# Optimization experiments

Measured on AMD Instinct MI355X. Metric: run time of the kernel, lower is better.

Reference implementation:

```python
import math
import jax, jax.numpy as jnp
from jax import lax
import numpy as np

D_MODEL = 1024
BATCH = 4
SEQ = 8192
DEPTH = 2
DEC_BATCH = 128
DEC_SEQ = 8
PAST_LEN = 16384

N_META = 16
EPS = 1e-6
POOL_GROUPS = 4
POOL_GROUP_DIM = D_MODEL // 8
POOL_WIDTH = POOL_GROUPS * POOL_GROUP_DIM
POOL_WINDOWS = (2, 4, 8, 16)
POOL_BUF = max(POOL_WINDOWS) - 1
DN_HEADS = 4
DN_DK = 128
DN_DV = 128
DN_QK = DN_HEADS * DN_DK
DN_VW = DN_HEADS * DN_DV
CONV_W = 4
CONV_CH = 2 * DN_QK + DN_VW
DN_CHUNK = 64
SWA_HEADS = 8
SWA_KV_HEADS = 2
SWA_GROUP = SWA_HEADS // SWA_KV_HEADS
SWA_HD = 64
SWA_WIDTH = SWA_HEADS * SWA_HD
SWA_KV_WIDTH = SWA_KV_HEADS * SWA_HD
SWA_WINDOW = 128
SWA_BLOCK = 128
ROPE_THETA = 10000.0
D_FF = 4 * D_MODEL
IN_SPLITS = (POOL_WIDTH, DN_QK, DN_QK, DN_VW, DN_VW, DN_HEADS, DN_HEADS,
             SWA_WIDTH, SWA_KV_WIDTH, SWA_KV_WIDTH, D_MODEL, D_MODEL, D_MODEL)
D_IN = sum(IN_SPLITS)


def rmsnorm(x, w):
    xf = x.astype(jnp.float32)
    y = xf * lax.rsqrt(jnp.mean(xf * xf, axis=-1, keepdims=True) + EPS)
    return (y * w.astype(jnp.float32)).astype(x.dtype)


def l2norm(x):
    xf = x.astype(jnp.float32)
    return (xf * lax.rsqrt(jnp.sum(xf * xf, axis=-1, keepdims=True) + EPS)).astype(x.dtype)


def rope(x, pos):
    half = x.shape[-1] // 2
    inv = ROPE_THETA ** (-jnp.arange(half, dtype=jnp.float32) / half)
    ang = pos.astype(jnp.float32)[:, None] * inv[None, :]
    cos = jnp.cos(ang)[None, :, None, :]
    sin = jnp.sin(ang)[None, :, None, :]
    xf = x.astype(jnp.float32)
    x1, x2 = xf[..., :half], xf[..., half:]
    return jnp.concatenate([x1 * cos - x2 * sin, x2 * cos + x1 * sin], axis=-1).astype(x.dtype)


def pool_mix(u, buf, pos0, w_pool, s_pool):
    B, T, _ = u.shape
    ext = jnp.concatenate([buf.astype(u.dtype), u], axis=1).astype(jnp.float32)
    c = jnp.cumsum(jnp.pad(ext, ((0, 0), (1, 0), (0, 0))), axis=1)
    end = c[:, POOL_BUF + 1:]
    pos = pos0 + jnp.arange(T)
    means = []
    for g, w in enumerate(POOL_WINDOWS):
        sl = slice(g * POOL_GROUP_DIM, (g + 1) * POOL_GROUP_DIM)
        start = c[:, POOL_BUF + 1 - w:POOL_BUF + 1 - w + T, sl]
        cnt = jnp.minimum(w, pos + 1).astype(jnp.float32)[None, :, None]
        means.append((end[..., sl] - start) / cnt)
    d = (jnp.concatenate(means, axis=-1) - ext[:, POOL_BUF:]).astype(u.dtype)
    d = d.reshape(B, T, POOL_GROUPS, POOL_GROUP_DIM)
    y = jnp.einsum('btgc,gcd->btgd', d, w_pool).reshape(B, T, POOL_WIDTH)
    return y * s_pool, ext[:, -POOL_BUF:].astype(u.dtype)


def short_conv(u, buf, w_conv):
    T = u.shape[1]
    ext = jnp.concatenate([buf.astype(u.dtype), u], axis=1)
    y = ext[:, 0:T] * w_conv[0]
    for j in range(1, CONV_W):
        y = y + ext[:, j:j + T] * w_conv[j]
    return jax.nn.silu(y), ext[:, T:]


def gated_delta(q, k, v, g, beta, S0, chunk):
    B, T, H, _ = q.shape
    DV = v.shape[-1]
    N = T // chunk
    f32 = jnp.float32

    def blk(x):
        return x.astype(f32).reshape(B, N, chunk, H, -1).transpose(1, 0, 3, 2, 4)

    qc, kc, vc = blk(q), blk(k), blk(v)
    gc = g.astype(f32).reshape(B, N, chunk, H).transpose(1, 0, 3, 2)
    bc = beta.astype(f32).reshape(B, N, chunk, H).transpose(1, 0, 3, 2)
    G = jnp.cumsum(gc, axis=-1)
    tri = jnp.tril(jnp.ones((chunk, chunk), bool))
    strict = jnp.tril(jnp.ones((chunk, chunk), bool), -1)
    decay = jnp.exp(jnp.where(tri, G[..., :, None] - G[..., None, :], -jnp.inf))
    kk = jnp.einsum('nbhid,nbhjd->nbhij', kc, kc)
    M = jnp.where(strict, kk * decay * bc[..., :, None], 0.0)
    eye = jnp.eye(chunk, dtype=f32)
    Tinv = lax.linalg.triangular_solve(eye + M, jnp.broadcast_to(eye, M.shape),
                                       left_side=True, lower=True, unit_diagonal=True)
    u = Tinv @ (vc * bc[..., None])
    w = Tinv @ (kc * (bc * jnp.exp(G))[..., None])
    qk = jnp.einsum('nbhid,nbhjd->nbhij', qc, kc) * decay
    qg = qc * jnp.exp(G)[..., None]
    kg = kc * jnp.exp(G[..., -1:] - G)[..., None]
    gl = jnp.exp(G[..., -1])

    def step(S, xs):
        qk_i, qg_i, kg_i, u_i, w_i, gl_i = xs
        dlt = u_i - w_i @ S
        o = qg_i @ S + qk_i @ dlt
        S = S * gl_i[..., None, None] + jnp.swapaxes(kg_i, -1, -2) @ dlt
        return S, o

    S, o = lax.scan(step, S0.astype(f32), (qk, qg, kg, u, w, gl))
    o = o.transpose(1, 0, 3, 2, 4).reshape(B, T, H, DV)
    return o.astype(v.dtype), S


def deltanet(q, k, v, z, b, a, conv_buf, S0, conv_w, a_log, dt_bias, onorm_w, segments):
    B, T, _ = q.shape
    qkv, conv_new = short_conv(jnp.concatenate([q, k, v], axis=-1), conv_buf, conv_w)
    q, k, v = jnp.split(qkv, [DN_QK, 2 * DN_QK], axis=-1)
    q = l2norm(q.reshape(B, T, DN_HEADS, DN_DK)) * (DN_DK ** -0.5)
    k = l2norm(k.reshape(B, T, DN_HEADS, DN_DK))
    v = v.reshape(B, T, DN_HEADS, DN_DV)
    beta = jax.nn.sigmoid(b.astype(jnp.float32))
    g = -jnp.exp(a_log.astype(jnp.float32)) * jax.nn.softplus(a.astype(jnp.float32) + dt_bias.astype(jnp.float32))
    S = S0
    outs = []
    start = 0
    for length, chunk in segments:
        sl = slice(start, start + length)
        o, S = gated_delta(q[:, sl], k[:, sl], v[:, sl], g[:, sl], beta[:, sl], S, chunk)
        outs.append(o)
        start += length
    o = jnp.concatenate(outs, axis=1)
    o = rmsnorm(o, onorm_w) * jax.nn.silu(z.reshape(B, T, DN_HEADS, DN_DV))
    return o.reshape(B, T, DN_VW), conv_new, S.astype(S0.dtype)


def sink_probs(s, mask, sink):
    s = jnp.where(mask, s, -jnp.inf)
    m = jnp.maximum(jnp.max(s, axis=-1, keepdims=True), sink)
    e = jnp.exp(s - m)
    return e / (jnp.sum(e, axis=-1, keepdims=True) + jnp.exp(sink - m))


def swa_prompt(q, k, v, sinks):
    B, L = q.shape[:2]
    P = (-L) % SWA_BLOCK
    nb = (L + P) // SWA_BLOCK
    f32 = jnp.float32
    qb = jnp.pad(q, ((0, 0), (P, 0), (0, 0), (0, 0))).reshape(B, nb, SWA_BLOCK, SWA_KV_HEADS, SWA_GROUP, SWA_HD)
    kp = jnp.pad(k, ((0, 0), (P + SWA_BLOCK, 0), (0, 0), (0, 0))).reshape(B, nb + 1, SWA_BLOCK, SWA_KV_HEADS, SWA_HD)
    vp = jnp.pad(v, ((0, 0), (P + SWA_BLOCK, 0), (0, 0), (0, 0))).reshape(B, nb + 1, SWA_BLOCK, SWA_KV_HEADS, SWA_HD)
    kw = jnp.concatenate([kp[:, :-1], kp[:, 1:]], axis=2)
    vw = jnp.concatenate([vp[:, :-1], vp[:, 1:]], axis=2)
    s = jnp.einsum('bnqkgd,bnjkd->bnkgqj', qb.astype(f32), kw.astype(f32)) * (SWA_HD ** -0.5)
    r = jnp.arange(SWA_BLOCK)[:, None]
    j = jnp.arange(2 * SWA_BLOCK)[None, :]
    diff = r - j + SWA_BLOCK
    kpos = jnp.arange(nb)[:, None, None] * SWA_BLOCK + j[None] - SWA_BLOCK - P
    mask = (diff >= 0) & (diff < SWA_WINDOW) & (kpos >= 0)
    sink = sinks.astype(f32).reshape(SWA_KV_HEADS, SWA_GROUP)[None, None, :, :, None, None]
    prob = sink_probs(s, mask[None, :, None, None], sink)
    o = jnp.einsum('bnkgqj,bnjkd->bnqkgd', prob, vw.astype(f32)).reshape(B, nb * SWA_BLOCK, SWA_WIDTH)
    return o[:, P:].astype(q.dtype)


def swa_sample(q, k, v, k_buf, v_buf, sinks):
    B, T = q.shape[:2]
    W = k_buf.shape[1]
    f32 = jnp.float32
    ke = jnp.concatenate([k_buf.astype(k.dtype), k], axis=1)
    ve = jnp.concatenate([v_buf.astype(v.dtype), v], axis=1)
    qg = q.reshape(B, T, SWA_KV_HEADS, SWA_GROUP, SWA_HD)
    s = jnp.einsum('btkgd,bjkd->bkgtj', qg.astype(f32), ke.astype(f32)) * (SWA_HD ** -0.5)
    diff = (jnp.arange(T)[:, None] + W) - jnp.arange(W + T)[None, :]
    mask = (diff >= 0) & (diff < SWA_WINDOW)
    sink = sinks.astype(f32).reshape(SWA_KV_HEADS, SWA_GROUP)[None, :, :, None, None]
    prob = sink_probs(s, mask, sink)
    o = jnp.einsum('bkgtj,bjkd->btkgd', prob, ve.astype(f32)).reshape(B, T, SWA_WIDTH)
    return o.astype(q.dtype), ke[:, -W:], ve[:, -W:]


def mixer(xn, p, pos0, pool_buf, conv_buf, S0, k_buf, v_buf, is_prompt):
    B, T, _ = xn.shape
    h = xn @ p['w_in']
    (u_a, q_b, k_b, v_b, z_b, b_b, a_b, q_c, k_c, v_c, g_a, g_b, g_c) = jnp.split(
        h, np.cumsum(IN_SPLITS)[:-1].tolist(), axis=-1)
    o_a, pool_new = pool_mix(u_a, pool_buf, pos0, p['pool_w'], p['pool_scale'])
    segments = ((N_META, N_META), (T - N_META, DN_CHUNK)) if is_prompt else ((T, T),)
    o_b, conv_new, S_new = deltanet(q_b, k_b, v_b, z_b, b_b, a_b, conv_buf, S0, p['dn_conv_w'],
                                    p['dn_a_log'], p['dn_dt_bias'], p['dn_onorm_w'], segments)
    pos = pos0 + jnp.arange(T)
    qh = rope(q_c.reshape(B, T, SWA_HEADS, SWA_HD), pos)
    kh = rope(k_c.reshape(B, T, SWA_KV_HEADS, SWA_HD), pos)
    vh = v_c.reshape(B, T, SWA_KV_HEADS, SWA_HD)
    if is_prompt:
        o_c = swa_prompt(qh, kh, vh, p['swa_sinks'])
        k_new, v_new = kh[:, -SWA_WINDOW:], vh[:, -SWA_WINDOW:]
    else:
        o_c, k_new, v_new = swa_sample(qh, kh, vh, k_buf, v_buf, p['swa_sinks'])
    m = (jax.nn.sigmoid(g_a) * (o_a @ p['proj_a'])
         + jax.nn.sigmoid(g_b) * (o_b @ p['proj_b'])
         + jax.nn.sigmoid(g_c) * (o_c @ p['proj_c']))
    return m @ p['w_out'], (pool_new, conv_new, S_new, k_new, v_new)


def block(x, p, pos0, pool_buf, conv_buf, S0, k_buf, v_buf, is_prompt):
    mix, new = mixer(rmsnorm(x, p['norm1_w']), p, pos0, pool_buf, conv_buf, S0, k_buf, v_buf, is_prompt)
    h = x + mix
    f = jnp.square(jax.nn.relu(rmsnorm(h, p['norm2_w']) @ p['w_up'])) @ p['w_down']
    return h + f, new


def setup_inputs(seed: int = 0) -> dict:
    key = jax.random.key(seed)
    ks = list(jax.random.split(key, 32))

    def nrm(i, shape, scale):
        return jax.random.normal(ks[i], shape, jnp.float32) * scale

    swa_buf = min(SWA_WINDOW, PAST_LEN)
# ... rest of the reference not shown
```

## Files before the change

kernel.hip:

```cpp
#include <hip/hip_runtime.h>
#include <hip/hip_cooperative_groups.h>
#include <cstdio>
#include <cstring>
namespace cg = cooperative_groups;

typedef unsigned short bfraw;
typedef __attribute__((ext_vector_type(8))) short bf16x8;
typedef __attribute__((ext_vector_type(4))) float f32x4;

#define NTHR 512
#ifndef ONE_LAUNCH
#define ONE_LAUNCH 1
#endif

constexpr int DM = 1024, TP = 8208, SEQ = 8192, NBP = 4, NBS = 128, TS = 8;
constexpr int ROWS_P = NBP * TP;
constexpr int ROWS = ROWS_P + NBS * TS;
constexpr int MP = 34048;
constexpr int D_IN = 6408, DFF = 4096;
constexpr int NCH = 129;
constexpr int NUNIT_P = NBP * NCH * 4;
constexpr int LD1 = 2048, LD2 = 1280;
constexpr float EPS = 1e-6f;

// ... 337 lines not shown
  const unsigned ldsw = (unsigned)wid * 1024u;
  const int aoff = lds_byte(wr * 64 + fr, fq * 8), boff = lds_byte(wc * 32 + fr, fq * 8);
#define G8_SA(b, h) (((b) * 2 + (h)) * HTB)
#define G8_SB(b, h) ((4 + (b) * 2 + (h)) * HTB)
#define G8_STAGE(bufoff, gbase, voff) do { _Pragma("unroll") for (int _i = 0; _i < 2; ++_i) \
    __builtin_amdgcn_global_load_lds((const unsigned*)((const char*)(gbase) + (voff)[_i]), (LAS unsigned*)(lds + (bufoff) + ldsw + _i * 8192), 16, 0, 0); } while (0)
#define G8_LDA(dst, b, h) do { _Pragma("unroll") for (int m = 0; m < 4; ++m) _Pragma("unroll") for (int k = 0; k < 2; ++k) dst[m][k] = *(const LAS bf16x8*)(lds + G8_SA(b, h) + aoff + m * 2048 + k * 1024); } while (0)
#define G8_LDB(dst, b, h) do { _Pragma("unroll") for (int n = 0; n < 2; ++n) _Pragma("unroll") for (int k = 0; k < 2; ++k) dst[n][k] = *(const LAS bf16x8*)(lds + G8_SB(b, h) + boff + n * 2048 + k * 1024); } while (0)
#define G8_MMA(ai, bj, At, Bt) do { __builtin_amdgcn_s_setprio(1); _Pragma("unroll") for (int m = 0; m < 4; ++m) _Pragma("unroll") for (int n = 0; n < 2; ++n) _Pragma("unroll") for (int k = 0; k < 2; ++k) \
    acc[ai][bj][m][n] = __builtin_amdgcn_mfma_f32_16x16x32_bf16(Bt[n][k], At[m][k], acc[ai][bj][m][n], 0, 0, 0); __builtin_amdgcn_s_setprio(0); } while (0)
#define G8_WAIT_V(n) asm volatile("s_waitcnt vmcnt(" #n ")" ::: "memory")
#define G8_WAIT_L(n) asm volatile("s_waitcnt lgkmcnt(" #n ")" ::: "memory")
#define G8_BAR __builtin_amdgcn_s_barrier()
#define G8_SCHED __builtin_amdgcn_sched_barrier(0)
  Unit cur, nxt; int ui = 0;
  if (!S.next(0, cur)) return;
  f32x4 acc[2][2][4][2];
#pragma unroll
  for (int a = 0; a < 2; ++a)
#pragma unroll
    for (int b = 0; b < 2; ++b)
#pragma unroll
      for (int m = 0; m < 4; ++m)
#pragma unroll
        for (int n = 0; n < 2; ++n) acc[a][b][m][n] = (f32x4){0.f, 0.f, 0.f, 0.f};
  bf16x8 At[4][2], B0[2][2], B1[2][2];
  const char* cA = (const char*)g.A + (size_t)cur.pm * tstepA + (size_t)cur.koff * 2; const char* cB = (const char*)g.Bt + (size_t)cur.pn * tstepB + (size_t)cur.koff * 2;
  G8_STAGE(G8_SB(0, 0), cB, voffB); G8_STAGE(G8_SA(0, 0), cA, voffA); G8_STAGE(G8_SB(0, 1), cB + hstepB, voffB); G8_STAGE(G8_SA(0, 1), cA + hstepA, voffA);
  if (wr == 1) G8_BAR;
  G8_WAIT_V(4); G8_BAR;
  G8_STAGE(G8_SB(1, 0), cB + kstep, voffB); G8_STAGE(G8_SA(1, 0), cA + kstep, voffA); G8_STAGE(G8_SB(1, 1), cB + hstepB + kstep, voffB);
  G8_WAIT_V(6); G8_BAR;
  for (;;) {
    const bool has_next = S.next(ui + 1, nxt);
    const char* nA = has_next ? (const char*)g.A + (size_t)nxt.pm * tstepA + (size_t)nxt.koff * 2 : cA; const char* nB = has_next ? (const char*)g.Bt + (size_t)nxt.pn * tstepB + (size_t)nxt.koff * 2 : cB;
    for (int t = 0; t < nt; t += 2) {
      const bool last = (t == nt - 2);
      const char* a1 = cA + (size_t)(t + 1) * kstep;
      const char* a2 = last ? nA : cA + (size_t)(t + 2) * kstep; const char* b2 = last ? nB : cB + (size_t)(t + 2) * kstep;
      const char* a3 = a2 + kstep; const char* b3 = b2 + kstep;
      G8_LDB(B0, 0, 0); G8_SCHED; G8_LDA(At, 0, 0); G8_STAGE(G8_SA(1, 1), a1 + hstepA, voffA);
      G8_WAIT_L(8); G8_BAR; G8_WAIT_L(0); G8_MMA(0, 0, At, B0); G8_BAR; G8_SCHED;
      G8_LDB(B1, 0, 1); G8_STAGE(G8_SB(0, 0), b2, voffB);
      G8_BAR; G8_WAIT_L(0); G8_MMA(0, 1, At, B1); G8_BAR;
      G8_LDA(At, 0, 1); G8_STAGE(G8_SA(0, 0), a2, voffA);
      G8_BAR; G8_WAIT_L(0); G8_MMA(1, 0, At, B0); G8_BAR; G8_SCHED;
      G8_STAGE(G8_SB(0, 1), b2 + hstepB, voffB);
      G8_WAIT_V(6); G8_BAR; G8_MMA(1, 1, At, B1); G8_BAR;
      G8_LDB(B0, 1, 0); G8_SCHED; G8_LDA(At, 1, 0); G8_STAGE(G8_SA(0, 1), a2 + hstepA, voffA);
      G8_WAIT_L(8); G8_BAR; G8_WAIT_L(0); G8_MMA(0, 0, At, B0); G8_BAR; G8_SCHED;
      G8_LDB(B1, 1, 1); G8_STAGE(G8_SB(1, 0), b3, voffB);
      G8_BAR; G8_WAIT_L(0); G8_MMA(0, 1, At, B1); G8_BAR;
      G8_LDA(At, 1, 1); G8_STAGE(G8_SA(1, 0), a3, voffA);
      G8_BAR; G8_WAIT_L(0); G8_MMA(1, 0, At, B0); G8_BAR; G8_SCHED;
      G8_STAGE(G8_SB(1, 1), b3 + hstepB, voffB);
      G8_WAIT_V(6); G8_BAR; G8_MMA(1, 1, At, B1); G8_BAR;
    }
    E(acc, cur, wr, wc, fr, fq);
    if (!has_next) break;
#pragma unroll
    for (int a = 0; a < 2; ++a)
#pragma unroll
      for (int b = 0; b < 2; ++b)
#pragma unroll
        for (int m = 0; m < 4; ++m)
#pragma unroll
          for (int n = 0; n < 2; ++n) acc[a][b][m][n] = (f32x4){0.f, 0.f, 0.f, 0.f};
    cur = nxt; cA = nA; cB = nB; ++ui;
  }
  G8_WAIT_V(0);
  if (wr == 0) G8_BAR;
  G8_BAR;
#undef G8_SA
#undef G8_SB
#undef G8_STAGE
#undef G8_LDA
#undef G8_LDB
#undef G8_MMA
#undef G8_WAIT_V
#undef G8_WAIT_L
#undef G8_BAR
#undef G8_SCHED
}

struct Proj3 { const char* A[3]; int lda[3]; const char* B[3]; int ntiles; };
template <class Epi>
__device__ __forceinline__ void gemm_phase_proj(LAS unsigned char* lds, const Proj3 g, int G, int c, Epi& E) {
  const int tid = opq(threadIdx.x), wid = __builtin_amdgcn_readfirstlane(tid >> 6), lane = tid & 63, wr = wid >> 2, wc = wid & 3, fr = lane & 15, fq = lane >> 4;
  constexpr int K = 512, nt = K / BK, LDB = 512;
  StaticOrder SO; SO.init(MP, 1024, 1, 0);
  unsigned vA[3][2], voffB[2];
#pragma unroll
  for (int i = 0; i < 2; ++i) { int R, C; stage_rc(tid * 16 + i * 8192, R, C);
#pragma unroll
    for (int x = 0; x < 3; ++x) vA[x][i] = (unsigned)(R * g.lda[x] + C) * 2u;
    voffB[i] = (unsigned)(R * LDB + C) * 2u; }
  const size_t kstep = (size_t)(BK * 2);
  const size_t hstepB = (size_t)HALF * LDB * 2, tstepB = 2 * hstepB;
  const unsigned ldsw = (unsigned)wid * 1024u;
  const int aoff = lds_byte(wr * 64 + fr, fq * 8), boff = lds_byte(wc * 32 + fr, fq * 8);
#define G8_SA(b, h) (((b) * 2 + (h)) * HTB)
#define G8_SB(b, h) ((4 + (b) * 2 + (h)) * HTB)
#define G8_STAGE(bufoff, gbase, voff) do { _Pragma("unroll") for (int _i = 0; _i < 2; ++_i) \
    __builtin_amdgcn_global_load_lds((const unsigned*)((const char*)(gbase) + (voff)[_i]), (LAS unsigned*)(lds + (bufoff) + ldsw + _i * 8192), 16, 0, 0); } while (0)
#define G8_LDA(dst, b, h) do { _Pragma("unroll") for (int m = 0; m < 4; ++m) _Pragma("unroll") for (int k = 0; k < 2; ++k) dst[m][k] = *(const LAS bf16x8*)(lds + G8_SA(b, h) + aoff + m * 2048 + k * 1024); } while (0)
#define G8_LDB(dst, b, h) do { _Pragma("unroll") for (int n = 0; n < 2; ++n) _Pragma("unroll") for (int k = 0; k < 2; ++k) dst[n][k] = *(const LAS bf16x8*)(lds + G8_SB(b, h) + boff + n * 2048 + k * 1024); } while (0)
#define G8_MMA(ai, bj, At, Bt) do { __builtin_amdgcn_s_setprio(1); _Pragma("unroll") for (int m = 0; m < 4; ++m) _Pragma("unroll") for (int n = 0; n < 2; ++n) _Pragma("unroll") for (int k = 0; k < 2; ++k) \
    acc[ai][bj][m][n] = __builtin_amdgcn_mfma_f32_16x16x32_bf16(Bt[n][k], At[m][k], acc[ai][bj][m][n], 0, 0, 0); __builtin_amdgcn_s_setprio(0); } while (0)
#define G8_WAIT_V(n) asm volatile("s_waitcnt vmcnt(" #n ")" ::: "memory")
#define G8_WAIT_L(n) asm volatile("s_waitcnt lgkmcnt(" #n ")" ::: "memory")
#define G8_BAR __builtin_amdgcn_s_barrier()
#define G8_SCHED __builtin_amdgcn_sched_barrier(0)
#define PJ_UNIT(i, u, x, ok) { const int tl_ = ((i) / 3) * G + c; ok = tl_ < g.ntiles; x = (i) % 3; if (ok) SO.next(tl_, u); }
#define PJ_SEL(dst, x) { dst[0] = (x) == 0 ? vA[0][0] : (x) == 1 ? vA[1][0] : vA[2][0]; dst[1] = (x) == 0 ? vA[0][1] : (x) == 1 ? vA[1][1] : vA[2][1]; }
#define PJ_LDA(x) ((x) == 0 ? g.lda[0] : (x) == 1 ? g.lda[1] : g.lda[2])
#define PJ_ABASE(x) ((x) == 0 ? g.A[0] : (x) == 1 ? g.A[1] : g.A[2])
#define PJ_BBASE(x) ((x) == 0 ? g.B[0] : (x) == 1 ? g.B[1] : g.B[2])
  Unit cur, nxt; int cx, nx = 0, ui = 0; bool ok;
  PJ_UNIT(0, cur, cx, ok)
  if (!ok) return;
  f32x4 acc[2][2][4][2];
#pragma unroll
  for (int a = 0; a < 2; ++a)
#pragma unroll
    for (int b = 0; b < 2; ++b)
#pragma unroll
      for (int m = 0; m < 4; ++m)
#pragma unroll
        for (int n = 0; n < 2; ++n) acc[a][b][m][n] = (f32x4){0.f, 0.f, 0.f, 0.f};
  bf16x8 At[4][2], B0[2][2], B1[2][2];
  unsigned voC[2], voN[2];
  PJ_SEL(voC, cx)
  size_t hC = (size_t)HALF * PJ_LDA(cx) * 2, hN = hC;
  const char* cA = PJ_ABASE(cx) + (size_t)cur.pm * 2 * hC; const char* cB = PJ_BBASE(cx) + (size_t)cur.pn * tstepB;
  G8_STAGE(G8_SB(0, 0), cB, voffB); G8_STAGE(G8_SA(0, 0), cA, voC); G8_STAGE(G8_SB(0, 1), cB + hstepB, voffB); G8_STAGE(G8_SA(0, 1), cA + hC, voC);
  if (wr == 1) G8_BAR;
  G8_WAIT_V(4); G8_BAR;
  G8_STAGE(G8_SB(1, 0), cB + kstep, voffB); G8_STAGE(G8_SA(1, 0), cA + kstep, voC); G8_STAGE(G8_SB(1, 1), cB + hstepB + kstep, voffB);
  G8_WAIT_V(6); G8_BAR;
  for (;;) {
    bool has_next; PJ_UNIT(ui + 1, nxt, nx, has_next)
    const char* nA = cA; const char* nB = cB; voN[0] = voC[0]; voN[1] = voC[1]; hN = hC;
    if (has_next) { PJ_SEL(voN, nx) hN = (size_t)HALF * PJ_LDA(nx) * 2; nA = PJ_ABASE(nx) + (size_t)nxt.pm * 2 * hN; nB = PJ_BBASE(nx) + (size_t)nxt.pn * tstepB; }
    for (int t = 0; t < nt; t += 2) {
      const bool last = (t == nt - 2);
      const char* a1 = cA + (size_t)(t + 1) * kstep;
      const char* a2 = last ? nA : cA + (size_t)(t + 2) * kstep; const char* b2 = last ? nB : cB + (size_t)(t + 2) * kstep;
      const char* a3 = a2 + kstep; const char* b3 = b2 + kstep;
      unsigned vo2[2]; vo2[0] = last ? voN[0] : voC[0]; vo2[1] = last ? voN[1] : voC[1];
      const size_t h2 = last ? hN : hC;
      G8_LDB(B0, 0, 0); G8_SCHED; G8_LDA(At, 0, 0); G8_STAGE(G8_SA(1, 1), a1 + hC, voC);
      G8_WAIT_L(8); G8_BAR; G8_WAIT_L(0); G8_MMA(0, 0, At, B0); G8_BAR; G8_SCHED;
      G8_LDB(B1, 0, 1); G8_STAGE(G8_SB(0, 0), b2, voffB);
      G8_BAR; G8_WAIT_L(0); G8_MMA(0, 1, At, B1); G8_BAR;
      G8_LDA(At, 0, 1); G8_STAGE(G8_SA(0, 0), a2, vo2);
      G8_BAR; G8_WAIT_L(0); G8_MMA(1, 0, At, B0); G8_BAR; G8_SCHED;
      G8_STAGE(G8_SB(0, 1), b2 + hstepB, voffB);
      G8_WAIT_V(6); G8_BAR; G8_MMA(1, 1, At, B1); G8_BAR;
      G8_LDB(B0, 1, 0); G8_SCHED; G8_LDA(At, 1, 0); G8_STAGE(G8_SA(0, 1), a2 + h2, vo2);
      G8_WAIT_L(8); G8_BAR; G8_WAIT_L(0); G8_MMA(0, 0, At, B0); G8_BAR; G8_SCHED;
      G8_LDB(B1, 1, 1); G8_STAGE(G8_SB(1, 0), b3, voffB);
      G8_BAR; G8_WAIT_L(0); G8_MMA(0, 1, At, B1); G8_BAR;
      G8_LDA(At, 1, 1); G8_STAGE(G8_SA(1, 0), a3, vo2);
      G8_BAR; G8_WAIT_L(0); G8_MMA(1, 0, At, B0); G8_BAR; G8_SCHED;
      G8_STAGE(G8_SB(1, 1), b3 + hstepB, voffB);
      G8_WAIT_V(6); G8_BAR; G8_MMA(1, 1, At, B1); G8_BAR;
    }
    E(acc, cur, cx, wr, wc, fr, fq);
    if (!has_next) break;
    if (cx == 2) {
#pragma unroll
      for (int a = 0; a < 2; ++a)
#pragma unroll
        for (int b = 0; b < 2; ++b)
#pragma unroll
          for (int m = 0; m < 4; ++m)
#pragma unroll
            for (int n = 0; n < 2; ++n) acc[a][b][m][n] = (f32x4){0.f, 0.f, 0.f, 0.f};
    }
    cur = nxt; cx = nx; cA = nA; cB = nB; voC[0] = voN[0]; voC[1] = voN[1]; hC = hN; ++ui;
  }
  G8_WAIT_V(0);
  if (wr == 0) G8_BAR;
  G8_BAR;
#undef G8_SA
#undef G8_SB
#undef G8_STAGE
#undef G8_LDA
#undef G8_LDB
#undef G8_MMA
#undef G8_WAIT_V
#undef G8_WAIT_L
#undef G8_BAR
#undef G8_SCHED
#undef PJ_UNIT
#undef PJ_SEL
#undef PJ_LDA
#undef PJ_ABASE
#undef PJ_BBASE
}
}

__device__ __forceinline__ void phase_norm(const Params& p, int mode, const float* __restrict__ nw, const float* __restrict__ wba,
                                           int tail_l = -1, char* sm = nullptr) {
  const int lane = opq(threadIdx.x) & 63, w = opq(threadIdx.x) >> 6;
  signed char* tt = (signed char*)sm;
  if (tail_l >= 0) {
    for (int i = opq(threadIdx.x); i < 133 * 4; i += NTHR) tt[i] = -1;
    __syncthreads();
    if (opq(threadIdx.x) < 20) {
      g8::StaticOrder S; S.init(MP, 1024, 1, 0); S.sub(512, 20, 1, 0);
      g8::Unit u; S.next(opq(threadIdx.x), u);
      tt[u.pm * 4 + u.pn] = (signed char)opq(threadIdx.x);
    }
    __syncthreads();
  }
  const float* PSo = (const float*)(p.ws + WS_D);
  bfraw* A = (bfraw*)(p.ws + WS_A);
  float* BA = (float*)(p.ws + WS_BA);
  float4 wv[4];
#pragma unroll
  for (int j = 0; j < 4; ++j) wv[j] = *(const float4*)(nw + j * 256 + lane * 4);
  float wq[16][8];
  if (wba) {
#pragma unroll
    for (int j = 0; j < 4; ++j)
#pragma unroll
      for (int e = 0; e < 4; ++e) {
        const int k = j * 256 + lane * 4 + e;
        const float nwk = (e == 0) ? wv[j].x : (e == 1) ? wv[j].y : (e == 2) ? wv[j].z : wv[j].w;
        const float4 a = *(const float4*)(wba + (size_t)k * D_IN), b = *(const float4*)(wba + (size_t)k * D_IN + 4);
        wq[j * 4 + e][0] = a.x * nwk; wq[j * 4 + e][1] = a.y * nwk; wq[j * 4 + e][2] = a.z * nwk; wq[j * 4 + e][3] = a.w * nwk;
        wq[j * 4 + e][4] = b.x * nwk; wq[j * 4 + e][5] = b.y * nwk; wq[j * 4 + e][6] = b.z * nwk; wq[j * 4 + e][7] = b.w * nwk;
      }
  }
  for (int r = blockIdx.x * 8 + w; r < MP; r += gridDim.x * 8) {
    bfraw* dst = A + (size_t)r * DM;
    if (r >= ROWS) {
#pragma unroll
      for (int j = 0; j < 4; ++j) *(uint2*)(dst + j * 256 + lane * 4) = make_uint2(0u, 0u);
      continue;
    }
    const float* src = mode ? (const float*)resid(p, r) : xsrc0(p, r);
    float4 v[4];
    float ss = 0.f;
#pragma unroll
    for (int j = 0; j < 4; ++j) {
      v[j] = *(const float4*)(src + j * 256 + lane * 4);
      if (tail_l >= 0) {
        const int t = tt[(r >> 8) * 4 + j];
        if (t >= 0) {
          if (tail_l == 0) v[j] = *(const float4*)(xsrc0(p, r) + j * 256 + lane * 4);
#pragma unroll
          for (int k = 0; k < 4; ++k) {
            const float4 a = *(const float4*)(PSo + (size_t)(t * 4 + k) * 65536 + (r & 255) * 256 + lane * 4);
            v[j].x += a.x; v[j].y += a.y; v[j].z += a.z; v[j].w += a.w;
          }
          *(float4*)(resid(p, r) + j * 256 + lane * 4) = v[j];
        }
      }
      ss += v[j].x * v[j].x + v[j].y * v[j].y + v[j].z * v[j].z + v[j].w * v[j].w;
    }
#pragma unroll
    for (int o = 32; o >= 1; o >>= 1) ss += __shfl_xor(ss, o);
    float rinv = rsqrtf(ss * (1.f / 1024.f) + EPS);
#pragma unroll
    for (int j = 0; j < 4; ++j) {
      uint2 o2;
      o2.x = pack2(v[j].x * rinv * wv[j].x, v[j].y * rinv * wv[j].y);
      o2.y = pack2(v[j].z * rinv * wv[j].z, v[j].w * rinv * wv[j].w);
      *(uint2*)(dst + j * 256 + lane * 4) = o2;
    }
    if (wba) {
      float d[8];
#pragma unroll
      for (int c = 0; c < 8; ++c) {
        float s = 0.f;
#pragma unroll
        for (int j = 0; j < 4; ++j)
          s += v[j].x * wq[j * 4 + 0][c] + v[j].y * wq[j * 4 + 1][c] + v[j].z * wq[j * 4 + 2][c] + v[j].w * wq[j * 4 + 3][c];
#pragma unroll
        for (int o = 32; o >= 1; o >>= 1) s += __shfl_xor(s, o);
        d[c] = s * rinv;
// ... 2 lines not shown
        *(float4*)(BA + (size_t)r * 8) = make_float4(d[0], d[1], d[2], d[3]);
        *(float4*)(BA + (size_t)r * 8 + 4) = make_float4(d[4], d[5], d[6], d[7]);
      }
    }
  }
}
__device__ __forceinline__ uint4 pack8v(f32x4 a, f32x4 b) {
  uint4 v; v.x = pack2(a[0], a[1]); v.y = pack2(a[2], a[3]); v.z = pack2(b[0], b[1]); v.w = pack2(b[2], b[3]); return v;
}

struct EpiP1 {
  bfraw* B1; bfraw* B2; float* BA; const float2* tab;
  __device__ __forceinline__ void operator()(const f32x4 (&acc)[2][2][4][2], const g8::Unit& u, int wr, int wc, int fr, int fq) const {
    const int pn = u.pn;
#pragma unroll
    for (int ai = 0; ai < 2; ++ai)
#pragma unroll
      for (int m = 0; m < 4; ++m) {
        const int row = u.pm * 256 + ai * 128 + wr * 64 + m * 16 + fr;
        int pi = 0;
        if (pn >= 10 && pn <= 12) pi = posidx_of_row(row);
#pragma unroll
        for (int bj = 0; bj < 2; ++bj) {
          const f32x4 v0 = acc[ai][bj][m][0], v1 = acc[ai][bj][m][1];
          const int lc0 = pn * 256 + bj * 128 + wc * 32;
          if (pn < 8) {
            *(uint4*)(B1 + (size_t)row * LD1 + lc0 + 8 * fq) = pack8v(v0, v1);
          } else if (pn < 10 || (pn == 12 && bj == 1)) {
            *(uint4*)(B2 + (size_t)row * LD2 + (lc0 - 2048) + 8 * fq) = pack8v(v0, v1);
          } else if (pn < 13) {
            const int hb = lc0 & ~63;
            const int d0 = 16 * (wc & 1) + 4 * fq;
            const float sc = (pn < 12) ? 0.125f : 1.0f;
            float o1[4], o2[4];
#pragma unroll
            for (int j = 0; j < 4; ++j) {
              const float2 cs = tab[pi * 32 + d0 + j];
              o1[j] = (v0[j] * cs.x - v1[j] * cs.y) * sc;
              o2[j] = (v1[j] * cs.x + v0[j] * cs.y) * sc;
            }
            uint2 w1, w2;
            w1.x = pack2(o1[0], o1[1]); w1.y = pack2(o1[2], o1[3]);
            w2.x = pack2(o2[0], o2[1]); w2.y = pack2(o2[2], o2[3]);
            bfraw* dst = B2 + (size_t)row * LD2 + (hb - 2048) + d0;
            *(uint2*)dst = w1;
            *(uint2*)(dst + 32) = w2;
          } else {
            if (bj == 0 && wc == 0 && fq == 0) {
              *(f32x4*)(BA + (size_t)row * 8) = v0;
              *(f32x4*)(BA + (size_t)row * 8 + 4) = v1;
            }
          }
        }
      }
  }
};
template <int ACT> struct EpiAct {
  bfraw* O0; bfraw* O1; int ldc; int split;
  __device__ __forceinline__ void operator()(const f32x4 (&acc)[2][2][4][2], const g8::Unit& u, int wr, int wc, int fr, int fq) const {
#pragma unroll
    for (int ai = 0; ai < 2; ++ai)
#pragma unroll
      for (int m = 0; m < 4; ++m) {
        const int row = u.pm * 256 + ai * 128 + wr * 64 + m * 16 + fr;
#pragma unroll
        for (int bj = 0; bj < 2; ++bj) {
          f32x4 v0 = acc[ai][bj][m][0], v1 = acc[ai][bj][m][1];
#pragma unroll
          for (int j = 0; j < 4; ++j) {
            if (ACT == 1) { v0[j] = sigmoidf_(v0[j]); v1[j] = sigmoidf_(v1[j]); }
            else { float a = fmaxf(v0[j], 0.f), b = fmaxf(v1[j], 0.f); v0[j] = a * a; v1[j] = b * b; }
          }
          const int c = u.pn * 256 + bj * 128 + wc * 32 + 8 * fq;
          bfraw* dst = (c < split) ? (O0 + (size_t)row * ldc + c) : (O1 + (size_t)row * ldc + (c - split));
          *(uint4*)dst = pack8v(v0, v1);
        }
      }
  }
};
struct EpiProj {
  bfraw* M; const bfraw* G0; const bfraw* G1; int csplit; int first;
  __device__ __forceinline__ void operator()(const f32x4 (&acc)[2][2][4][2], const g8::Unit& u, int wr, int wc, int fr, int fq) const {
#pragma unroll
    for (int ai = 0; ai < 2; ++ai)
#pragma unroll
      for (int m = 0; m < 4; ++m) {
        const int row = u.pm * 256 + ai * 128 + wr * 64 + m * 16 + fr;
#pragma unroll
        for (int bj = 0; bj < 2; ++bj) {
          const int c = u.pn * 256 + bj * 128 + wc * 32 + 8 * fq;
          const bfraw* G = (c < csplit) ? G0 : G1;
          float gv[8], mv[8];
          unpack8(*(const uint4*)(G + (size_t)row * 2048 + c), gv);
          if (!first) unpack8(*(const uint4*)(M + (size_t)row * DM + c), mv);
          else {
#pragma unroll
            for (int j = 0; j < 8; ++j) mv[j] = 0.f;
          }
          const f32x4 v0 = acc[ai][bj][m][0], v1 = acc[ai][bj][m][1];
#pragma unroll
          for (int j = 0; j < 4; ++j) { mv[j] += gv[j] * v0[j]; mv[4 + j] += gv[4 + j] * v1[j]; }
          *(uint4*)(M + (size_t)row * DM + c) = pack8(mv);
        }
      }
  }
};
struct EpiResid {
  const Params* p; int from_input; int atomic;
  __device__ __forceinline__ void operator()(const f32x4 (&acc)[2][2][4][2], const g8::Unit& u, int wr, int wc, int fr, int fq) const {
#pragma unroll
    for (int ai = 0; ai < 2; ++ai)
#pragma unroll
      for (int m = 0; m < 4; ++m) {
        const int row = u.pm * 256 + ai * 128 + wr * 64 + m * 16 + fr;
        if (row < ROWS) {
          float* xd = resid(*p, row);
          const float* xs = from_input ? xsrc0(*p, row) : (const float*)xd;
#pragma unroll
          for (int bj = 0; bj < 2; ++bj)
#pragma unroll
            for (int n = 0; n < 2; ++n) {
              const int c = u.pn * 256 + bj * 128 + wc * 32 + 16 * n + 4 * fq;
              if (atomic) {
#pragma unroll
                for (int j = 0; j < 4; ++j) unsafeAtomicAdd(xd + c + j, acc[ai][bj][m][n][j]);
              } else {
                f32x4 x = *(const f32x4*)(xs + c);
                *(f32x4*)(xd + c) = x + acc[ai][bj][m][n];
              }
            }
        }
      }
  }
};

struct EpiPart {
  float* PS; int tile0; int ks;
  __device__ __forceinline__ void operator()(const f32x4 (&acc)[2][2][4][2], const g8::Unit& u, int wr, int wc, int fr, int fq) const {
    float* base = PS + (size_t)(u.seq) * 65536;
#pragma unroll
    for (int ai = 0; ai < 2; ++ai)
#pragma unroll
      for (int m = 0; m < 4; ++m) {
        const int rl = ai * 128 + wr * 64 + m * 16 + fr;
#pragma unroll
        for (int bj = 0; bj < 2; ++bj)
#pragma unroll
          for (int n = 0; n < 2; ++n) {
            const int c = bj * 128 + wc * 32 + 16 * n + 4 * fq;
            *(f32x4*)(base + rl * 256 + c) = acc[ai][bj][m][n];
          }
      }
  }
};
__device__ __forceinline__ void phase_p1(const Params& p, char* sm) {
  g8::Gemm g{(const bfraw*)(p.ws + WS_A), (const bfraw*)(p.ws + WS_W) + WE_IN, MP, NIN, DM, DM, DM};
  g8::StaticOrder S; S.init(MP, NIN, gridDim.x, blockIdx.x);
  EpiP1 E{(bfraw*)(p.ws + WS_B1), (bfraw*)(p.ws + WS_B2), (float*)(p.ws + WS_BA), (const float2*)(p.ws + WS_ROPE)};
  g8::gemm_phase(( LAS unsigned char*)sm, g, S, E);
}
__device__ __forceinline__ void phase_gate(const Params& p, char* sm, int part, int G, int c) {
  g8::Gemm g{(const bfraw*)(p.ws + WS_A), (const bfraw*)(p.ws + WS_W) + WE_IN + (size_t)NIN * DM, MP, 3072, DM, DM, DM};
  g8::GateOrder S{part, G, c};
  EpiAct<1> E{(bfraw*)(p.ws + WS_B1) + 512, (bfraw*)(p.ws + WS_D), 2048, 1536};
  g8::gemm_phase((LAS unsigned char*)sm, g, S, E);
}
struct EpiProjH {
  bfraw* M; const bfraw* GB; const bfraw* GD;
  __device__ __forceinline__ const bfraw* gp(int row, int gcol) const {
    return (gcol < 1536) ? GB + (size_t)row * 2048 + gcol : GD + (size_t)row * 2048 + (gcol - 1536);
  }
  __device__ __forceinline__ void operator()(f32x4 (&acc)[2][2][4][2], const g8::Unit& u, int x, int wr, int wc, int fr, int fq) const {
#pragma unroll
    for (int ai = 0; ai < 2; ++ai)
#pragma unroll
      for (int m = 0; m < 4; ++m) {
        const int row = u.pm * 256 + ai * 128 + wr * 64 + m * 16 + fr;
#pragma unroll
        for (int bj = 0; bj < 2; ++bj) {
          const int c = u.pn * 256 + bj * 128 + wc * 32 + 8 * fq;
          float sc[8];
          if (x < 2) {
            float g0[8], g1[8];
            unpack8(*(const uint4*)gp(row, x * 1024 + c), g0);
            unpack8(*(const uint4*)gp(row, (x + 1) * 1024 + c), g1);
#pragma unroll
            for (int j = 0; j < 8; ++j) sc[j] = g0[j] * __builtin_amdgcn_rcpf(fmaxf(g1[j], 1e-20f));
          } else {
            unpack8(*(const uint4*)gp(row, 2048 + c), sc);
          }
#pragma unroll
          for (int j = 0; j < 4; ++j) { acc[ai][bj][m][0][j] *= sc[j]; acc[ai][bj][m][1][j] *= sc[4 + j]; }
          if (x == 2) *(uint4*)(M + (size_t)row * DM + c) = pack8v(acc[ai][bj][m][0], acc[ai][bj][m][1]);
        }
      }
  }
};
__device__ __forceinline__ void phase_proj(const Params& p, char* sm) {
  const bfraw* W = (const bfraw*)(p.ws + WS_W);
  g8::Proj3 g;
  g.A[0] = (const char*)(p.ws + WS_OA); g.lda[0] = 512; g.B[0] = (const char*)(W + WE_PA);
  g.A[1] = (const char*)(p.ws + WS_B1); g.lda[1] = LD1; g.B[1] = (const char*)(W + WE_PB);
  g.A[2] = (const char*)((const bfraw*)(p.ws + WS_B2) + 512); g.lda[2] = LD2; g.B[2] = (const char*)(W + WE_PC);
  g.ntiles = 532;
  EpiProjH E{(bfraw*)(p.ws + WS_M), (const bfraw*)(p.ws + WS_B1) + 512, (const bfraw*)(p.ws + WS_D)};
  g8::gemm_phase_proj((LAS unsigned char*)sm, g, gridDim.x, blockIdx.x, E);
}
constexpr int OUT_FULL = 512, OUT_TAIL = 20, OUT_KS = 4;
__device__ __forceinline__ void phase_out(const Params& p, int l, char* sm) {
  {
    g8::Gemm g{(const bfraw*)(p.ws + WS_M), (const bfraw*)(p.ws + WS_W) + WE_OUT, MP, 1024, DM, DM, DM};
    g8::StaticOrder S; S.init(MP, 1024, gridDim.x, blockIdx.x); S.sub(0, OUT_FULL, 1, 0);
    EpiResid E{&p, l == 0 ? 1 : 0, 0};
    g8::gemm_phase((LAS unsigned char*)sm, g, S, E);
  }
  {
    g8::Gemm g{(const bfraw*)(p.ws + WS_M), (const bfraw*)(p.ws + WS_W) + WE_OUT, MP, 1024, DM / OUT_KS, DM, DM};
    g8::StaticOrder S; S.init(MP, 1024, gridDim.x, blockIdx.x); S.sub(OUT_FULL, OUT_TAIL, OUT_KS, DM / OUT_KS);
    EpiPart E{(float*)(p.ws + WS_D), OUT_FULL, OUT_KS};
    g8::gemm_phase((LAS unsigned char*)sm, g, S, E);
  }
}
__device__ __forceinline__ void phase_up(const Params& p, char* sm) {
  g8::Gemm g{(const bfraw*)(p.ws + WS_A), (const bfraw*)(p.ws + WS_W) + WE_UP, MP, DFF, DM, DM, DM};
  g8::StaticOrder S; S.init(MP, DFF, gridDim.x, blockIdx.x);
  EpiAct<2> E{(bfraw*)(p.ws + WS_HID), (bfraw*)(p.ws + WS_HID), DFF, 1 << 30};
  g8::gemm_phase((LAS unsigned char*)sm, g, S, E);
}
constexpr int DOWN_FULL = 512, DOWN_TAIL = 20, DOWN_KS = 8;
__device__ __forceinline__ void phase_down(const Params& p, char* sm) {
  {
    g8::Gemm g{(const bfraw*)(p.ws + WS_HID), (const bfraw*)(p.ws + WS_W) + WE_DOWN, MP, 1024, DFF, DFF, DFF};
    g8::StaticOrder S; S.init(MP, 1024, gridDim.x, blockIdx.x); S.sub(0, DOWN_FULL, 1, 0);
    EpiResid E{&p, 0, 0};
    g8::gemm_phase((LAS unsigned char*)sm, g, S, E);
  }
  {
    g8::Gemm g{(const bfraw*)(p.ws + WS_HID), (const bfraw*)(p.ws + WS_W) + WE_DOWN, MP, 1024, DFF / DOWN_KS, DFF, DFF};
    g8::StaticOrder S; S.init(MP, 1024, gridDim.x, blockIdx.x); S.sub(DOWN_FULL, DOWN_TAIL, DOWN_KS, DFF / DOWN_KS);
    EpiPart E{(float*)(p.ws + WS_A), DOWN_FULL, DOWN_KS};
    g8::gemm_phase((LAS unsigned char*)sm, g, S, E);
  }
}
__device__ __forceinline__ void down_reduce(const Params& p) {
  const float* PS = (const float*)(p.ws + WS_A);
  g8::StaticOrder S; S.init(MP, 1024, 1, 0); S.sub(DOWN_FULL, DOWN_TAIL, 1, 0);
  for (int i = blockIdx.x * NTHR + opq(threadIdx.x); i < DOWN_TAIL * 16384; i += gridDim.x * NTHR) {
    const int t = i >> 14, e = i & 16383, rl = e >> 6, c4 = (e & 63) * 4;
    g8::Unit u; S.next(t, u);
    const int row = u.pm * 256 + rl;
    if (row >= ROWS) continue;
    f32x4 s = (f32x4){0.f, 0.f, 0.f, 0.f};
#pragma unroll
    for (int k = 0; k < DOWN_KS; ++k) s += *(const f32x4*)(PS + (size_t)(t * DOWN_KS + k) * 65536 + rl * 256 + c4);
    float* xd = resid(p, row) + u.pn * 256 + c4;
    *(f32x4*)xd = *(const f32x4*)xd + s;
  }
}

__device__ __forceinline__ void pool_item(const Params& p, int l, int it, char* smem_c) {
  const int tid = opq(threadIdx.x), lane = tid & 63, w = tid >> 6, r = lane & 15, q = lane >> 4;
  bfraw* dA = (bfraw*)smem_c;
  bfraw* sW = (bfraw*)(smem_c + 64 * 136 * 2);
  bfraw* U = (bfraw*)(smem_c + 52224);
  const bfraw* B1 = (const bfraw*)(p.ws + WS_B1);
  bfraw* OA = (bfraw*)(p.ws + WS_OA);
  const int rt = it >> 2, g = it & 3;
  int grow0, nrows, t0 = 0;
  const bool isP = rt < NBP * NCH;
  if (isP) { int b = rt / NCH, i = rt - b * NCH; t0 = i * 64; nrows = min(64, TP - t0); grow0 = b * TP + t0; }
  else { grow0 = ROWS_P + (rt - NBP * NCH) * 64; nrows = 64; }
  const int wnd = 2 << g;
  {
    uint4 sv[6];
    const int nch = isP ? 79 * 16 : 184 * 16;
#pragma unroll
    for (int i = 0; i < 6; ++i) {
      const int c = tid + i * NTHR;
      uint4 v = make_uint4(0u, 0u, 0u, 0u);
      if (c < nch) {
        const int rr = c >> 4, ch = c & 15;
        if (isP) {
          const int t = t0 - 15 + rr;
          if (t >= 0 && t < TP) v = *(const uint4*)(B1 + (size_t)(grow0 - 15 + rr) * LD1 + g * 128 + ch * 8);
        } else {
          const int sg = rr / 23, pp = rr - sg * 23;
          const int bb = ((grow0 - ROWS_P) >> 3) + sg;
          if (pp < 15) {
            const float* s = p.state_pool + ((size_t)(l * NBS + bb) * 15 + pp) * 512 + g * 128 + ch * 8;
// ... 783 lines not shown
```

Baseline: 4.240 ms.

## Split fused three-branch projection into separate GEMM passes and batch epilogue loads

Removes the custom fused projection GEMM, which chained the three branch GEMMs through one register accumulator using gate-ratio rescaling. It is replaced by three standard gemm_phase calls that each read-modify-write the merged output with the gate applied in the epilogue. The gated-accumulate and residual epilogues now issue all their global loads for a row block before doing any arithmetic, to overlap memory latency, and the unused atomic residual path is dropped. This trades the gate-ratio division and the special kernel for extra round trips of the merged activation through memory.

New measurement: 4.104 ms. -3.2%, faster.

```diff
diff --git a/kernel.hip b/kernel.hip
--- a/kernel.hip
+++ b/kernel.hip
@@ -443,123 +443,6 @@
 #undef G8_BAR
 #undef G8_SCHED
 }
-
-struct Proj3 { const char* A[3]; int lda[3]; const char* B[3]; int ntiles; };
-template <class Epi>
-__device__ __forceinline__ void gemm_phase_proj(LAS unsigned char* lds, const Proj3 g, int G, int c, Epi& E) {
-  const int tid = opq(threadIdx.x), wid = __builtin_amdgcn_readfirstlane(tid >> 6), lane = tid & 63, wr = wid >> 2, wc = wid & 3, fr = lane & 15, fq = lane >> 4;
-  constexpr int K = 512, nt = K / BK, LDB = 512;
-  StaticOrder SO; SO.init(MP, 1024, 1, 0);
-  unsigned vA[3][2], voffB[2];
-#pragma unroll
-  for (int i = 0; i < 2; ++i) { int R, C; stage_rc(tid * 16 + i * 8192, R, C);
-#pragma unroll
-    for (int x = 0; x < 3; ++x) vA[x][i] = (unsigned)(R * g.lda[x] + C) * 2u;
-    voffB[i] = (unsigned)(R * LDB + C) * 2u; }
-  const size_t kstep = (size_t)(BK * 2);
-  const size_t hstepB = (size_t)HALF * LDB * 2, tstepB = 2 * hstepB;
-  const unsigned ldsw = (unsigned)wid * 1024u;
-  const int aoff = lds_byte(wr * 64 + fr, fq * 8), boff = lds_byte(wc * 32 + fr, fq * 8);
-#define G8_SA(b, h) (((b) * 2 + (h)) * HTB)
-#define G8_SB(b, h) ((4 + (b) * 2 + (h)) * HTB)
-#define G8_STAGE(bufoff, gbase, voff) do { _Pragma("unroll") for (int _i = 0; _i < 2; ++_i) \
-    __builtin_amdgcn_global_load_lds((const unsigned*)((const char*)(gbase) + (voff)[_i]), (LAS unsigned*)(lds + (bufoff) + ldsw + _i * 8192), 16, 0, 0); } while (0)
-#define G8_LDA(dst, b, h) do { _Pragma("unroll") for (int m = 0; m < 4; ++m) _Pragma("unroll") for (int k = 0; k < 2; ++k) dst[m][k] = *(const LAS bf16x8*)(lds + G8_SA(b, h) + aoff + m * 2048 + k * 1024); } while (0)
-#define G8_LDB(dst, b, h) do { _Pragma("unroll") for (int n = 0; n < 2; ++n) _Pragma("unroll") for (int k = 0; k < 2; ++k) dst[n][k] = *(const LAS bf16x8*)(lds + G8_SB(b, h) + boff + n * 2048 + k * 1024); } while (0)
-#define G8_MMA(ai, bj, At, Bt) do { __builtin_amdgcn_s_setprio(1); _Pragma("unroll") for (int m = 0; m < 4; ++m) _Pragma("unroll") for (int n = 0; n < 2; ++n) _Pragma("unroll") for (int k = 0; k < 2; ++k) \
-    acc[ai][bj][m][n] = __builtin_amdgcn_mfma_f32_16x16x32_bf16(Bt[n][k], At[m][k], acc[ai][bj][m][n], 0, 0, 0); __builtin_amdgcn_s_setprio(0); } while (0)
-#define G8_WAIT_V(n) asm volatile("s_waitcnt vmcnt(" #n ")" ::: "memory")
-#define G8_WAIT_L(n) asm volatile("s_waitcnt lgkmcnt(" #n ")" ::: "memory")
-#define G8_BAR __builtin_amdgcn_s_barrier()
-#define G8_SCHED __builtin_amdgcn_sched_barrier(0)
-#define PJ_UNIT(i, u, x, ok) { const int tl_ = ((i) / 3) * G + c; ok = tl_ < g.ntiles; x = (i) % 3; if (ok) SO.next(tl_, u); }
-#define PJ_SEL(dst, x) { dst[0] = (x) == 0 ? vA[0][0] : (x) == 1 ? vA[1][0] : vA[2][0]; dst[1] = (x) == 0 ? vA[0][1] : (x) == 1 ? vA[1][1] : vA[2][1]; }
-#define PJ_LDA(x) ((x) == 0 ? g.lda[0] : (x) == 1 ? g.lda[1] : g.lda[2])
-#define PJ_ABASE(x) ((x) == 0 ? g.A[0] : (x) == 1 ? g.A[1] : g.A[2])
-#define PJ_BBASE(x) ((x) == 0 ? g.B[0] : (x) == 1 ? g.B[1] : g.B[2])
-  Unit cur, nxt; int cx, nx = 0, ui = 0; bool ok;
-  PJ_UNIT(0, cur, cx, ok)
-  if (!ok) return;
-  f32x4 acc[2][2][4][2];
-#pragma unroll
-  for (int a = 0; a < 2; ++a)
-#pragma unroll
-    for (int b = 0; b < 2; ++b)
-#pragma unroll
-      for (int m = 0; m < 4; ++m)
-#pragma unroll
-        for (int n = 0; n < 2; ++n) acc[a][b][m][n] = (f32x4){0.f, 0.f, 0.f, 0.f};
-  bf16x8 At[4][2], B0[2][2], B1[2][2];
-  unsigned voC[2], voN[2];
-  PJ_SEL(voC, cx)
-  size_t hC = (size_t)HALF * PJ_LDA(cx) * 2, hN = hC;
-  const char* cA = PJ_ABASE(cx) + (size_t)cur.pm * 2 * hC; const char* cB = PJ_BBASE(cx) + (size_t)cur.pn * tstepB;
-  G8_STAGE(G8_SB(0, 0), cB, voffB); G8_STAGE(G8_SA(0, 0), cA, voC); G8_STAGE(G8_SB(0, 1), cB + hstepB, voffB); G8_STAGE(G8_SA(0, 1), cA + hC, voC);
-  if (wr == 1) G8_BAR;
-  G8_WAIT_V(4); G8_BAR;
-  G8_STAGE(G8_SB(1, 0), cB + kstep, voffB); G8_STAGE(G8_SA(1, 0), cA + kstep, voC); G8_STAGE(G8_SB(1, 1), cB + hstepB + kstep, voffB);
-  G8_WAIT_V(6); G8_BAR;
-  for (;;) {
-    bool has_next; PJ_UNIT(ui + 1, nxt, nx, has_next)
-    const char* nA = cA; const char* nB = cB; voN[0] = voC[0]; voN[1] = voC[1]; hN = hC;
-    if (has_next) { PJ_SEL(voN, nx) hN = (size_t)HALF * PJ_LDA(nx) * 2; nA = PJ_ABASE(nx) + (size_t)nxt.pm * 2 * hN; nB = PJ_BBASE(nx) + (size_t)nxt.pn * tstepB; }
-    for (int t = 0; t < nt; t += 2) {
-      const bool last = (t == nt - 2);
-      const char* a1 = cA + (size_t)(t + 1) * kstep;
-      const char* a2 = last ? nA : cA + (size_t)(t + 2) * kstep; const char* b2 = last ? nB : cB + (size_t)(t + 2) * kstep;
-      const char* a3 = a2 + kstep; const char* b3 = b2 + kstep;
-      unsigned vo2[2]; vo2[0] = last ? voN[0] : voC[0]; vo2[1] = last ? voN[1] : voC[1];
-      const size_t h2 = last ? hN : hC;
-      G8_LDB(B0, 0, 0); G8_SCHED; G8_LDA(At, 0, 0); G8_STAGE(G8_SA(1, 1), a1 + hC, voC);
-      G8_WAIT_L(8); G8_BAR; G8_WAIT_L(0); G8_MMA(0, 0, At, B0); G8_BAR; G8_SCHED;
-      G8_LDB(B1, 0, 1); G8_STAGE(G8_SB(0, 0), b2, voffB);
-      G8_BAR; G8_WAIT_L(0); G8_MMA(0, 1, At, B1); G8_BAR;
-      G8_LDA(At, 0, 1); G8_STAGE(G8_SA(0, 0), a2, vo2);
-      G8_BAR; G8_WAIT_L(0); G8_MMA(1, 0, At, B0); G8_BAR; G8_SCHED;
-      G8_STAGE(G8_SB(0, 1), b2 + hstepB, voffB);
-      G8_WAIT_V(6); G8_BAR; G8_MMA(1, 1, At, B1); G8_BAR;
-      G8_LDB(B0, 1, 0); G8_SCHED; G8_LDA(At, 1, 0); G8_STAGE(G8_SA(0, 1), a2 + h2, vo2);
-      G8_WAIT_L(8); G8_BAR; G8_WAIT_L(0); G8_MMA(0, 0, At, B0); G8_BAR; G8_SCHED;
-      G8_LDB(B1, 1, 1); G8_STAGE(G8_SB(1, 0), b3, voffB);
-      G8_BAR; G8_WAIT_L(0); G8_MMA(0, 1, At, B1); G8_BAR;
-      G8_LDA(At, 1, 1); G8_STAGE(G8_SA(1, 0), a3, vo2);
-      G8_BAR; G8_WAIT_L(0); G8_MMA(1, 0, At, B0); G8_BAR; G8_SCHED;
-      G8_STAGE(G8_SB(1, 1), b3 + hstepB, voffB);
-      G8_WAIT_V(6); G8_BAR; G8_MMA(1, 1, At, B1); G8_BAR;
-    }
-    E(acc, cur, cx, wr, wc, fr, fq);
-    if (!has_next) break;
-    if (cx == 2) {
-#pragma unroll
-      for (int a = 0; a < 2; ++a)
-#pragma unroll
-        for (int b = 0; b < 2; ++b)
-#pragma unroll
-          for (int m = 0; m < 4; ++m)
-#pragma unroll
-            for (int n = 0; n < 2; ++n) acc[a][b][m][n] = (f32x4){0.f, 0.f, 0.f, 0.f};
-    }
-    cur = nxt; cx = nx; cA = nA; cB = nB; voC[0] = voN[0]; voC[1] = voN[1]; hC = hN; ++ui;
-  }
-  G8_WAIT_V(0);
-  if (wr == 0) G8_BAR;
-  G8_BAR;
-#undef G8_SA
-#undef G8_SB
-#undef G8_STAGE
-#undef G8_LDA
-#undef G8_LDB
-#undef G8_MMA
-#undef G8_WAIT_V
-#undef G8_WAIT_L
-#undef G8_BAR
-#undef G8_SCHED
-#undef PJ_UNIT
-#undef PJ_SEL
-#undef PJ_LDA
-#undef PJ_ABASE
-#undef PJ_BBASE
-}
 }
 
 __device__ __forceinline__ void phase_norm(const Params& p, int mode, const float* __restrict__ nw, const float* __restrict__ wba,
@@ -728,7 +611,8 @@
   bfraw* M; const bfraw* G0; const bfraw* G1; int csplit; int first;
   __device__ __forceinline__ void operator()(const f32x4 (&acc)[2][2][4][2], const g8::Unit& u, int wr, int wc, int fr, int fq) const {
 #pragma unroll
-    for (int ai = 0; ai < 2; ++ai)
+    for (int ai = 0; ai < 2; ++ai) {
+      uint4 gq[8], mq[8];
 #pragma unroll
       for (int m = 0; m < 4; ++m) {
         const int row = u.pm * 256 + ai * 128 + wr * 64 + m * 16 + fr;
@@ -736,47 +620,63 @@
         for (int bj = 0; bj < 2; ++bj) {
           const int c = u.pn * 256 + bj * 128 + wc * 32 + 8 * fq;
           const bfraw* G = (c < csplit) ? G0 : G1;
+          gq[m * 2 + bj] = *(const uint4*)(G + (size_t)row * 2048 + c);
+          if (!first) mq[m * 2 + bj] = *(const uint4*)(M + (size_t)row * DM + c);
+          else mq[m * 2 + bj] = make_uint4(0u, 0u, 0u, 0u);
+        }
+      }
+#pragma unroll
+      for (int m = 0; m < 4; ++m) {
+        const int row = u.pm * 256 + ai * 128 + wr * 64 + m * 16 + fr;
+#pragma unroll
+        for (int bj = 0; bj < 2; ++bj) {
+          const int c = u.pn * 256 + bj * 128 + wc * 32 + 8 * fq;
           float gv[8], mv[8];
-          unpack8(*(const uint4*)(G + (size_t)row * 2048 + c), gv);
-          if (!first) unpack8(*(const uint4*)(M + (size_t)row * DM + c), mv);
-          else {
-#pragma unroll
-            for (int j = 0; j < 8; ++j) mv[j] = 0.f;
-          }
+          unpack8(gq[m * 2 + bj], gv);
+          unpack8(mq[m * 2 + bj], mv);
           const f32x4 v0 = acc[ai][bj][m][0], v1 = acc[ai][bj][m][1];
 #pragma unroll
           for (int j = 0; j < 4; ++j) { mv[j] += gv[j] * v0[j]; mv[4 + j] += gv[4 + j] * v1[j]; }
           *(uint4*)(M + (size_t)row * DM + c) = pack8(mv);
         }
       }
+    }
   }
 };
 struct EpiResid {
   const Params* p; int from_input; int atomic;
   __device__ __forceinline__ void operator()(const f32x4 (&acc)[2][2][4][2], const g8::Unit& u, int wr, int wc, int fr, int fq) const {
 #pragma unroll
-    for (int ai = 0; ai < 2; ++ai)
+    for (int ai = 0; ai < 2; ++ai) {
+      f32x4 xq[4][2][2];
+#pragma unroll
+      for (int m = 0; m < 4; ++m) {
+        const int row = u.pm * 256 + ai * 128 + wr * 64 + m * 16 + fr;
+        const int rr = row < ROWS ? row : ROWS - 1;
+        const float* xs = from_input ? xsrc0(*p, rr) : (const float*)resid(*p, rr);
+#pragma unroll
+        for (int bj = 0; bj < 2; ++bj)
+#pragma unroll
+          for (int n = 0; n < 2; ++n) {
+            const int c = u.pn * 256 + bj * 128 + wc * 32 + 16 * n + 4 * fq;
+            xq[m][bj][n] = *(const f32x4*)(xs + c);
+          }
+      }
 #pragma unroll
       for (int m = 0; m < 4; ++m) {
         const int row = u.pm * 256 + ai * 128 + wr * 64 + m * 16 + fr;
         if (row < ROWS) {
           float* xd = resid(*p, row);
-          const float* xs = from_input ? xsrc0(*p, row) : (const float*)xd;
 #pragma unroll
           for (int bj = 0; bj < 2; ++bj)
 #pragma unroll
             for (int n = 0; n < 2; ++n) {
               const int c = u.pn * 256 + bj * 128 + wc * 32 + 16 * n + 4 * fq;
-              if (atomic) {
-#pragma unroll
-                for (int j = 0; j < 4; ++j) unsafeAtomicAdd(xd + c + j, acc[ai][bj][m][n][j]);
-              } else {
-                f32x4 x = *(const f32x4*)(xs + c);
-                *(f32x4*)(xd + c) = x + acc[ai][bj][m][n];
-              }
+              *(f32x4*)(xd + c) = xq[m][bj][n] + acc[ai][bj][m][n];
             }
         }
       }
+    }
   }
 };
 
@@ -811,46 +711,26 @@
   EpiAct<1> E{(bfraw*)(p.ws + WS_B1) + 512, (bfraw*)(p.ws + WS_D), 2048, 1536};
   g8::gemm_phase((LAS unsigned char*)sm, g, S, E);
 }
-struct EpiProjH {
-  bfraw* M; const bfraw* GB; const bfraw* GD;
-  __device__ __forceinline__ const bfraw* gp(int row, int gcol) const {
-    return (gcol < 1536) ? GB + (size_t)row * 2048 + gcol : GD + (size_t)row * 2048 + (gcol - 1536);
-  }
-  __device__ __forceinline__ void operator()(f32x4 (&acc)[2][2][4][2], const g8::Unit& u, int x, int wr, int wc, int fr, int fq) const {
-#pragma unroll
-    for (int ai = 0; ai < 2; ++ai)
-#pragma unroll
-      for (int m = 0; m < 4; ++m) {
-        const int row = u.pm * 256 + ai * 128 + wr * 64 + m * 16 + fr;
-#pragma unroll
-        for (int bj = 0; bj < 2; ++bj) {
-          const int c = u.pn * 256 + bj * 128 + wc * 32 + 8 * fq;
-          float sc[8];
-          if (x < 2) {
-            float g0[8], g1[8];
-            unpack8(*(const uint4*)gp(row, x * 1024 + c), g0);
-            unpack8(*(const uint4*)gp(row, (x + 1) * 1024 + c), g1);
-#pragma unroll
-            for (int j = 0; j < 8; ++j) sc[j] = g0[j] * __builtin_amdgcn_rcpf(fmaxf(g1[j], 1e-20f));
-          } else {
-            unpack8(*(const uint4*)gp(row, 2048 + c), sc);
-          }
-#pragma unroll
-          for (int j = 0; j < 4; ++j) { acc[ai][bj][m][0][j] *= sc[j]; acc[ai][bj][m][1][j] *= sc[4 + j]; }
-          if (x == 2) *(uint4*)(M + (size_t)row * DM + c) = pack8v(acc[ai][bj][m][0], acc[ai][bj][m][1]);
-        }
-      }
-  }
-};
 __device__ __forceinline__ void phase_proj(const Params& p, char* sm) {
   const bfraw* W = (const bfraw*)(p.ws + WS_W);
-  g8::Proj3 g;
-  g.A[0] = (const char*)(p.ws + WS_OA); g.lda[0] = 512; g.B[0] = (const char*)(W + WE_PA);
-  g.A[1] = (const char*)(p.ws + WS_B1); g.lda[1] = LD1; g.B[1] = (const char*)(W + WE_PB);
-  g.A[2] = (const char*)((const bfraw*)(p.ws + WS_B2) + 512); g.lda[2] = LD2; g.B[2] = (const char*)(W + WE_PC);
-  g.ntiles = 532;
-  EpiProjH E{(bfraw*)(p.ws + WS_M), (const bfraw*)(p.ws + WS_B1) + 512, (const bfraw*)(p.ws + WS_D)};
-  g8::gemm_phase_proj((LAS unsigned char*)sm, g, gridDim.x, blockIdx.x, E);
+  const bfraw* GB = (const bfraw*)(p.ws + WS_B1) + 512;
+  const bfraw* GD = (const bfraw*)(p.ws + WS_D);
+  g8::StaticOrder S; S.init(MP, 1024, gridDim.x, blockIdx.x);
+  {
+    g8::Gemm g{(const bfraw*)(p.ws + WS_OA), W + WE_PA, MP, 1024, 512, 512, 512};
+    EpiProj E{(bfraw*)(p.ws + WS_M), GB, GB, 1024, 1};
+    g8::gemm_phase((LAS unsigned char*)sm, g, S, E);
+  }
+  {
+    g8::Gemm g{(const bfraw*)(p.ws + WS_B1), W + WE_PB, MP, 1024, 512, LD1, 512};
+    EpiProj E{(bfraw*)(p.ws + WS_M), GB + 1024, GD - 512, 512, 0};
+    g8::gemm_phase((LAS unsigned char*)sm, g, S, E);
+  }
+  {
+    g8::Gemm g{(const bfraw*)(p.ws + WS_B2) + 512, W + WE_PC, MP, 1024, 512, LD2, 512};
+    EpiProj E{(bfraw*)(p.ws + WS_M), GD + 512, GD + 512, 0, 0};
+    g8::gemm_phase((LAS unsigned char*)sm, g, S, E);
+  }
 }
 constexpr int OUT_FULL = 512, OUT_TAIL = 20, OUT_KS = 4;
 __device__ __forceinline__ void phase_out(const Params& p, int l, char* sm) {
```
